# Performance work log

Hardware: AMD Instinct MI355X
Metric: run time of the kernel (lower is better)

## Reference

```python
import math
import jax
import jax.numpy as jnp
from jax import lax

D_MODEL = 1024
BATCH = 8
SEQ = 8192
DEPTH = 2
DEC_BATCH = 16
DEC_SEQ = 16
PAST_LEN = 1024

CHUNK = 64
N_EVEN = (DEPTH + 1) // 2
N_ODD = DEPTH // 2
RMS_EPS = 1e-6
L2_EPS = 1e-6

S5_WIDTH = D_MODEL // 2
S5_GROUP = 16
S5_GROUPS = S5_WIDTH // S5_GROUP
S5_P = 64

GDN_DK = 128
GDN_DV = 128
GDN_HEADS = (D_MODEL - S5_WIDTH) // GDN_DV
GDN_QK = GDN_HEADS * GDN_DK
GDN_V = GDN_HEADS * GDN_DV
GDN_CONV = 4
GDN_CONV_CH = 2 * GDN_QK + GDN_V

OFF_QKV = S5_WIDTH
OFF_Z = OFF_QKV + GDN_CONV_CH
OFF_B = OFF_Z + GDN_V
OFF_A = OFF_B + GDN_HEADS
IN_COLS = OFF_A + GDN_HEADS
D_MIX_AB = S5_WIDTH + GDN_V

SWA_HEADS = 16
SWA_KV_HEADS = 4
SWA_GROUPS = SWA_HEADS // SWA_KV_HEADS
SWA_HEAD_DIM = 64
WINDOW = 128
WIN_CHUNKS = -(-WINDOW // CHUNK)
KV_WIN = min(WINDOW, PAST_LEN)

D_FF = -(-8 * D_MODEL // (3 * 256)) * 256


def rmsnorm(x, w):
    xf = x.astype(jnp.float32)
    y = xf * lax.rsqrt(jnp.mean(xf * xf, axis=-1, keepdims=True) + RMS_EPS)
    return (y * w.astype(jnp.float32)).astype(x.dtype)


def l2norm(x):
    return x * lax.rsqrt(jnp.sum(x * x, axis=-1, keepdims=True) + L2_EPS)


def swiglu(h, w_gate, w_up, w_down):
    return (jax.nn.silu(h @ w_gate) * (h @ w_up)) @ w_down


def s5_mixer(u, x0_re, x0_im, lam_re, lam_im, log_dt, b_re, b_im, c_re, c_im, d, w_glu, b_glu, chunk):
    f32 = jnp.float32
    bsz, L, _ = u.shape
    n = L // chunk
    uf = u.astype(f32).reshape(bsz, L, S5_GROUPS, S5_GROUP)
    lam = lax.complex(lam_re.astype(f32), lam_im.astype(f32))
    dt = jnp.exp(log_dt.astype(f32))[:, None]
    lam_bar = jnp.exp(lam * dt)
    b_bar = ((lam_bar - 1.0) / lam)[..., None] * lax.complex(b_re.astype(f32), b_im.astype(f32))
    c = lax.complex(c_re.astype(f32), c_im.astype(f32))
    a_blk = jnp.broadcast_to(lam_bar, (bsz, chunk, S5_GROUPS, S5_P))

    def combine(e1, e2):
        a1, b1 = e1
        a2, b2 = e2
        return a1 * a2, a2 * b1 + b2

    def step(carry, u_blk):
        bu = jnp.einsum('gpc,btgc->btgp', b_bar, u_blk.astype(jnp.complex64))
        bu = bu.at[:, 0].add(lam_bar * carry)
        _, xs = lax.associative_scan(combine, (a_blk, bu), axis=1)
        y_blk = jnp.einsum('gcp,btgp->btgc', c, xs).real
        return xs[:, -1], y_blk

    x0 = lax.complex(x0_re.astype(f32), x0_im.astype(f32))
    u_blocks = jnp.moveaxis(uf.reshape(bsz, n, chunk, S5_GROUPS, S5_GROUP), 1, 0)
    x_last, y = lax.scan(step, x0, u_blocks)
    y = jnp.moveaxis(y, 0, 1).reshape(bsz, L, S5_GROUPS, S5_GROUP)
    y = y + d.astype(f32).reshape(S5_GROUPS, S5_GROUP) * uf
    y = y.reshape(bsz, L, S5_WIDTH).astype(u.dtype)
    z = jax.nn.gelu(y)
    out = z * jax.nn.sigmoid(z @ w_glu + b_glu)
    return out, x_last.real, x_last.imag


def causal_conv(x, buf, w):
    L = x.shape[1]
    xp = jnp.concatenate([buf.astype(x.dtype), x], axis=1)
    y = xp[:, 0:L] * w[0]
    for j in range(1, GDN_CONV):
        y = y + xp[:, j:j + L] * w[j]
    return y, xp[:, -(GDN_CONV - 1):]


def gated_delta_chunked(q, k, v, g, beta, s0, chunk):
    bsz, L, H, _ = q.shape
    n = L // chunk

    def blk(t):
        t = t.reshape((bsz, n, chunk, H) + t.shape[3:])
        return jnp.moveaxis(t, 3, 1)

    q, k, v, g, beta = blk(q), blk(k), blk(v), blk(g), blk(beta)
    gc = jnp.cumsum(g, axis=-1)
    idx = jnp.arange(chunk)
    incl = idx[:, None] >= idx[None, :]
    strict = idx[:, None] > idx[None, :]
    decay = jnp.exp(jnp.where(incl, gc[..., :, None] - gc[..., None, :], -jnp.inf))
    kb = k * beta[..., None]
    a_mat = jnp.where(strict, jnp.einsum('bhnid,bhnjd->bhnij', kb, k) * decay, 0.0)
    eye = jnp.eye(chunk, dtype=q.dtype)
    t_inv = lax.linalg.triangular_solve(a_mat + eye, jnp.broadcast_to(eye, a_mat.shape),
                                        left_side=True, lower=True, unit_diagonal=True)
    gexp = jnp.exp(gc)[..., None]
    u_val = t_inv @ (v * beta[..., None])
    w_key = t_inv @ (kb * gexp)
    q_dec = q * gexp
    attn = jnp.einsum('bhnid,bhnjd->bhnij', q, k) * decay
    k_dec = k * jnp.exp(gc[..., -1:] - gc)[..., None]
    g_last = jnp.exp(gc[..., -1])

    def step(s, xs):
        u_c, w_c, q_c, a_c, k_c, gl = xs
        v_new = u_c - w_c @ s
        o = q_c @ s + a_c @ v_new
        s = s * gl[..., None, None] + jnp.swapaxes(k_c, -1, -2) @ v_new
        return s, o

    xs = tuple(jnp.moveaxis(t, 2, 0) for t in (u_val, w_key, q_dec, attn, k_dec, g_last))
    s_fin, o = lax.scan(step, s0, xs)
    o = jnp.moveaxis(jnp.moveaxis(o, 0, 2), 1, 3).reshape(bsz, L, H, -1)
    return o, s_fin


def gdn_mixer(qkv, z, b, a, conv_buf, s0, conv_w, a_log, dt_bias, norm_w, chunk):
    f32 = jnp.float32
    bsz, L, _ = qkv.shape
    y, new_buf = causal_conv(qkv, conv_buf, conv_w)
    y = jax.nn.silu(y).astype(f32)
    q = l2norm(y[..., :GDN_QK].reshape(bsz, L, GDN_HEADS, GDN_DK)) * (GDN_DK ** -0.5)
    k = l2norm(y[..., GDN_QK:2 * GDN_QK].reshape(bsz, L, GDN_HEADS, GDN_DK))
    v = y[..., 2 * GDN_QK:].reshape(bsz, L, GDN_HEADS, GDN_DV)
    beta = jax.nn.sigmoid(b.astype(f32))
    g = -jnp.exp(a_log.astype(f32)) * jax.nn.softplus(a.astype(f32) + dt_bias.astype(f32))
    o, s_fin = gated_delta_chunked(q, k, v, g, beta, s0.astype(f32), chunk)
    o = rmsnorm(o, norm_w) * jax.nn.silu(z.astype(f32).reshape(bsz, L, GDN_HEADS, GDN_DV))
    return o.reshape(bsz, L, GDN_V).astype(qkv.dtype), s_fin, new_buf


def mixer_ab(h, x0_re, x0_im, s0, conv_buf, w_in, lam_re, lam_im, log_dt, b_re, b_im, c_re, c_im,
             d, w_glu, b_glu, conv_w, a_log, dt_bias, norm_w, w_out, chunk):
    proj = h @ w_in
    a_out, x_re, x_im = s5_mixer(proj[..., :OFF_QKV], x0_re, x0_im, lam_re, lam_im, log_dt,
                                 b_re, b_im, c_re, c_im, d, w_glu, b_glu, chunk)
    b_out, s_fin, new_buf = gdn_mixer(proj[..., OFF_QKV:OFF_Z], proj[..., OFF_Z:OFF_B],
                                      proj[..., OFF_B:OFF_A], proj[..., OFF_A:IN_COLS],
                                      conv_buf, s0, conv_w, a_log, dt_bias, norm_w, chunk)
    out = jnp.concatenate([a_out, b_out], axis=-1) @ w_out
    return out, x_re, x_im, s_fin, new_buf


def sink_softmax(scores, sinks):
    sk = jnp.broadcast_to(sinks.astype(jnp.float32).reshape(SWA_KV_HEADS, SWA_GROUPS, 1, 1),
                          scores.shape[:-1] + (1,))
    return jax.nn.softmax(jnp.concatenate([scores, sk], axis=-1), axis=-1)[..., :-1]


def swa_prompt(h, wq, wk, wv, sinks, wo):
    bsz, L, _ = h.shape
    n = L // CHUNK
    span = (WIN_CHUNKS + 1) * CHUNK
    q = (h @ wq).reshape(bsz, n, CHUNK, SWA_KV_HEADS, SWA_GROUPS, SWA_HEAD_DIM)
    k = (h @ wk).reshape(bsz, L, SWA_KV_HEADS, SWA_HEAD_DIM)
    v = (h @ wv).reshape(bsz, L, SWA_KV_HEADS, SWA_HEAD_DIM)
    pad = ((0, 0), (WIN_CHUNKS, 0), (0, 0), (0, 0), (0, 0))
    kp = jnp.pad(k.reshape(bsz, n, CHUNK, SWA_KV_HEADS, SWA_HEAD_DIM), pad)
    vp = jnp.pad(v.reshape(bsz, n, CHUNK, SWA_KV_HEADS, SWA_HEAD_DIM), pad)
    kband = jnp.concatenate([kp[:, j:j + n] for j in range(WIN_CHUNKS + 1)], axis=2)
    vband = jnp.concatenate([vp[:, j:j + n] for j in range(WIN_CHUNKS + 1)], axis=2)
    key_chunk = jnp.arange(n)[:, None] - WIN_CHUNKS + jnp.arange(span)[None, :] // CHUNK
    valid = key_chunk >= 0
    scores = jnp.einsum('bnqkgd,bnskd->bnkgqs', q, kband).astype(jnp.float32) * (SWA_HEAD_DIM ** -0.5)
    scores = jnp.where(valid[None, :, None, None, None, :], scores, -1e30)
    p = sink_softmax(scores, sinks).astype(vband.dtype)
    o = jnp.einsum('bnkgqs,bnskd->bnqkgd', p, vband).reshape(bsz, L, SWA_HEADS * SWA_HEAD_DIM)
    return o @ wo, k[:, -KV_WIN:], v[:, -KV_WIN:]


def swa_sample(h, cache_k, cache_v, wq, wk, wv, sinks, wo):
    bsz, L, _ = h.shape
    q = (h @ wq).reshape(bsz, L, SWA_KV_HEADS, SWA_GROUPS, SWA_HEAD_DIM)
    k_new = (h @ wk).reshape(bsz, L, SWA_KV_HEADS, SWA_HEAD_DIM)
    v_new = (h @ wv).reshape(bsz, L, SWA_KV_HEADS, SWA_HEAD_DIM)
    k_all = jnp.concatenate([cache_k.astype(k_new.dtype), k_new], axis=1)
    v_all = jnp.concatenate([cache_v.astype(v_new.dtype), v_new], axis=1)
    scores = jnp.einsum('bqkgd,bskd->bkgqs', q, k_all).astype(jnp.float32) * (SWA_HEAD_DIM ** -0.5)
    p = sink_softmax(scores, sinks).astype(v_all.dtype)
    o = jnp.einsum('bkgqs,bskd->bqkgd', p, v_all).reshape(bsz, L, SWA_HEADS * SWA_HEAD_DIM)
    return o @ wo, k_all[:, -KV_WIN:], v_all[:, -KV_WIN:]


def trunk(x, s5_re, s5_im, gdn_s, gdn_conv, kv_k, kv_v, p, is_prompt):
    chunk = CHUNK if is_prompt else x.shape[1]
    n_re, n_im, n_s, n_conv, n_k, n_v = [], [], [], [], [], []
# ... rest of the reference not shown
```

## Files before the change

kernel.hip:

```cpp
#include <hip/hip_runtime.h>
#include <hip/hip_cooperative_groups.h>
#include <cstdio>
namespace cg = cooperative_groups;

#define LAS __attribute__((address_space(3)))
typedef unsigned short bf16_t;
typedef short bf16x8 __attribute__((ext_vector_type(8)));
typedef short bf16x4 __attribute__((ext_vector_type(4)));
typedef float f32x4 __attribute__((ext_vector_type(4)));
typedef unsigned u32x4 __attribute__((ext_vector_type(4)));
typedef unsigned u32x2 __attribute__((ext_vector_type(2)));

constexpr int TP = 65536;
constexpr int TS = 256;
constexpr int T = TP + TS;
constexpr int DM = 1024;
constexpr int NCH = 4160;
constexpr int CRG = 4352;
constexpr int CRV = 4112;

constexpr size_t al256(size_t x) { return (x + 255) & ~(size_t)255; }
constexpr size_t WS_W1T = 0;
constexpr size_t WS_WGLU = WS_W1T + (size_t)2816 * 1024 * 2;
constexpr size_t WS_WOUT = WS_WGLU + (size_t)512 * 512 * 2;
// ... 124 lines not shown
    PG8_STAGE(PG8_SB(0, 0), cB, voffB); PG8_STAGE(PG8_SB(0, 1), cB + hstepB, voffB); PG8_STAGE(PG8_SA(0, 0), cA, voffA); PG8_STAGE(PG8_SA(0, 1), cA + hstepA, voffA);
    if (wr == 1) PG8_BAR;
    PG8_WAIT_V(2); PG8_BAR;
    PG8_STAGE(PG8_SB(1, 0), cB + kstep, voffB); PG8_STAGE(PG8_SA(1, 0), cA + kstep, voffA); PG8_STAGE(PG8_SB(1, 1), cB + hstepB + kstep, voffB);
    PG8_WAIT_V(6); PG8_BAR;
    for (;;) {
        const bool has_next = S.next(ui + 1, nxt);
        const char* nA = has_next ? (const char*)g.A + (size_t)nxt.pm * tstepA : cA; const char* nB = has_next ? (const char*)g.Bt + (size_t)nxt.pn * tstepB : cB;
        for (int t = 0; t < nt; t += 2) {
            const bool last = (t == nt - 2);
            const char* a1 = cA + (size_t)(t + 1) * kstep;
            const char* a2 = last ? nA : cA + (size_t)(t + 2) * kstep; const char* b2 = last ? nB : cB + (size_t)(t + 2) * kstep;
            const char* a3 = a2 + kstep; const char* b3 = b2 + kstep;
            PG8_LDB(B0, 0, 0); PG8_LDB(B1, 0, 1); PG8_SCHED; PG8_LDA(At, 0, 0); PG8_STAGE(PG8_SA(1, 1), a1 + hstepA, voffA);
            PG8_WAIT_V(8); PG8_WAIT_L(0); PG8_BAR; PG8_MMA(0, 0, At, B0); PG8_MMA(0, 1, At, B1); PG8_BAR; PG8_SCHED;
            PG8_LDA(At, 0, 1); PG8_STAGE(PG8_SB(0, 0), b2, voffB); PG8_STAGE(PG8_SB(0, 1), b2 + hstepB, voffB); PG8_STAGE(PG8_SA(0, 0), a2, voffA);
            PG8_WAIT_V(8); PG8_WAIT_L(0); PG8_BAR; PG8_MMA(1, 0, At, B0); PG8_MMA(1, 1, At, B1); PG8_BAR; PG8_SCHED;
            PG8_LDB(B0, 1, 0); PG8_LDB(B1, 1, 1); PG8_SCHED; PG8_LDA(At, 1, 0); PG8_STAGE(PG8_SA(0, 1), a2 + hstepA, voffA);
            PG8_WAIT_V(8); PG8_WAIT_L(0); PG8_BAR; PG8_MMA(0, 0, At, B0); PG8_MMA(0, 1, At, B1); PG8_BAR; PG8_SCHED;
            PG8_LDA(At, 1, 1); PG8_STAGE(PG8_SB(1, 0), b3, voffB); PG8_STAGE(PG8_SB(1, 1), b3 + hstepB, voffB); PG8_STAGE(PG8_SA(1, 0), a3, voffA);
            PG8_WAIT_V(8); PG8_WAIT_L(0); PG8_BAR; PG8_MMA(1, 0, At, B0); PG8_MMA(1, 1, At, B1); PG8_BAR; PG8_SCHED;
        }
        if (wr == 0) PG8_BAR;
        { int frE = fr, fqE = fq; asm volatile("" : "+v"(frE), "+v"(fqE)); E(acc, cur, wr, wc, frE, fqE); }
        if (!has_next) break;
#pragma unroll
        for (int a = 0; a < 2; ++a)
#pragma unroll
            for (int b = 0; b < 2; ++b)
#pragma unroll
                for (int m = 0; m < 4; ++m)
#pragma unroll
                    for (int n = 0; n < 2; ++n) acc[a][b][m][n] = (f32x4){0.f, 0.f, 0.f, 0.f};
        cur = nxt; cA = nA; cB = nB; ++ui;
        if (wr == 1) PG8_BAR;
    }
    PG8_WAIT_V(0);
    PG8_BAR;
#undef PG8_SA
#undef PG8_SB
#undef PG8_STAGE
#undef PG8_LDA
#undef PG8_LDB
#undef PG8_MMA
#undef PG8_WAIT_V
#undef PG8_WAIT_L
#undef PG8_BAR
// ... 22 lines not shown
                        else if (pn < 8) dst = qkvraw + (size_t)r * 1536 + (c0 - 512);
                        else dst = zg + (size_t)r * 512 + (c0 - 2048);
                        *(u32x4*)dst = w; } } }
    }
};
struct EpiS {
    static constexpr bool PERM = false;
    float* ss;
    __device__ __forceinline__ void operator()(const f32x4 (&acc)[2][2][4][2], const Unit& u, int wr, int wc, int fr, int fq) const {
        const int row0 = u.pm * 256 + wr * 64 + fr, col0 = wc * 32 + 4 * fq;
#pragma unroll
        for (int ai = 0; ai < 2; ++ai)
#pragma unroll
            for (int m = 0; m < 4; ++m) { float* rp = ss + (size_t)(row0 + ai * 128 + m * 16) * 128 + col0;
#pragma unroll
                for (int n = 0; n < 2; ++n) *(f32x4*)(rp + n * 16) = acc[ai][0][m][n]; }
    }
};
struct EpiY {
    static constexpr bool PERM = true;
    const bf16_t* ucat; const float* dvec; bf16_t* zs5;
    __device__ __forceinline__ void operator()(const f32x4 (&acc)[2][2][4][2], const Unit& u, int wr, int wc, int fr, int fq) const {
        const int g = u.pn, crow0 = u.pm * 256 + wr * 64 + fr;
#pragma unroll
        for (int ai = 0; ai < 2; ++ai)
#pragma unroll
            for (int m = 0; m < 4; ++m) { const int crow = crow0 + ai * 128 + m * 16, cr = crow - g * CRG;
                if (cr < CRV) {
#pragma unroll
                    for (int bj = 0; bj < 2; ++bj) { const int n0 = bj * 128 + wc * 32 + 8 * fq, tl = n0 >> 4, cp = n0 & 15;
                        const f32x4 d0 = *(const f32x4*)(dvec + g * 16 + cp), d1 = *(const f32x4*)(dvec + g * 16 + cp + 4);
                        const u32x4 uw = *(const u32x4*)(ucat + (size_t)crow * 384 + n0); f32x4 u0, u1; unpack8(uw, u0, u1);
                        f32x4 y0 = acc[ai][bj][m][0] + d0 * u0, y1 = acc[ai][bj][m][1] + d1 * u1;
#pragma unroll
                        for (int j = 0; j < 4; ++j) { y0[j] = gelu_tanh_f(y0[j]); y1[j] = gelu_tanh_f(y1[j]); }
                        *(u32x4*)(zs5 + (size_t)(cr * 16 + tl) * 512 + g * 16 + cp) = pack8(y0, y1); } }
                asm volatile("" ::: "memory"); }
    }
};
struct EpiGlu {
    static constexpr bool PERM = true;
    const bf16_t* zs5; const float* bglu; bf16_t* mixin;
    __device__ __forceinline__ void operator()(const f32x4 (&acc)[2][2][4][2], const Unit& u, int wr, int wc, int fr, int fq) const {
        const int row0 = u.pm * 256 + wr * 64 + fr;
#pragma unroll
        for (int bj = 0; bj < 2; ++bj) { const int c0 = u.pn * 256 + bj * 128 + wc * 32 + 8 * fq;
            const f32x4 b0 = *(const f32x4*)(bglu + c0), b1 = *(const f32x4*)(bglu + c0 + 4);
#pragma unroll
            for (int ai = 0; ai < 2; ++ai)
#pragma unroll
                for (int m = 0; m < 4; ++m) { const int r = row0 + ai * 128 + m * 16;
                    const u32x4 zw = *(const u32x4*)(zs5 + (size_t)r * 512 + c0); f32x4 z0, z1; unpack8(zw, z0, z1);
                    f32x4 o0, o1;
#pragma unroll
                    for (int j = 0; j < 4; ++j) { o0[j] = z0[j] * sigmoid_f(acc[ai][bj][m][0][j] + b0[j]); o1[j] = z1[j] * sigmoid_f(acc[ai][bj][m][1][j] + b1[j]); }
                    *(u32x4*)(mixin + (size_t)r * 1024 + c0) = pack8(o0, o1); } }
    }
};
struct EpiRes {
    static constexpr bool PERM = false;
    const float* base_p; const float* base_s; bf16_t* xb; float* sumsq;
    __device__ __forceinline__ void operator()(const f32x4 (&acc)[2][2][4][2], const Unit& u, int wr, int wc, int fr, int fq) const {
        const int row0 = u.pm * 256 + wr * 64 + fr, col0 = u.pn * 256 + wc * 32 + 4 * fq;
#pragma unroll
        for (int ai = 0; ai < 2; ++ai)
#pragma unroll
            for (int m = 0; m < 4; ++m) { const int r = row0 + ai * 128 + m * 16; float s = 0.f;
                const float* bp = base_p ? ((r < TP) ? base_p + (size_t)r * 1024 : base_s + (size_t)(r - TP) * 1024) : nullptr;
#pragma unroll
                for (int bj = 0; bj < 2; ++bj)
#pragma unroll
                    for (int n = 0; n < 2; ++n) { const int c = col0 + bj * 128 + n * 16; f32x4 b;
                        if (bp) b = *(const f32x4*)(bp + c);
                        else { const u32x2 bw = *(const u32x2*)(xb + (size_t)r * 1024 + c); b = (f32x4){bflo(bw.x), bfhi(bw.x), bflo(bw.y), bfhi(bw.y)}; }
                        const f32x4 v = b + acc[ai][bj][m][n];
                        u32x2 w; w.x = cvt_pk_bf16(v[0], v[1]); w.y = cvt_pk_bf16(v[2], v[3]); *(u32x2*)(xb + (size_t)r * 1024 + c) = w;
                        s += (v[0] * v[0] + v[1] * v[1]) + (v[2] * v[2] + v[3] * v[3]); }
                s += __shfl_xor(s, 16); s += __shfl_xor(s, 32);
                if (fq == 0) atomicAdd(sumsq + r, s);
                asm volatile("" ::: "memory"); }
    }
};
struct EpiFF {
    static constexpr bool PERM = true;
    const float* sumsq; bf16_t* act;
    __device__ __forceinline__ void operator()(const f32x4 (&acc)[2][2][4][2], const Unit& u, int wr, int wc, int fr, int fq) const {
        const int row0 = u.pm * 256 + wr * 64 + fr, c0 = u.pn * 128 + wc * 32 + 8 * fq;
#pragma unroll
        for (int ai = 0; ai < 2; ++ai)
#pragma unroll
            for (int m = 0; m < 4; ++m) { const int r = row0 + ai * 128 + m * 16; const float rs = rsqrtf(sumsq[r] * (1.0f / 1024.0f) + 1e-6f);
                f32x4 o0, o1;
#pragma unroll
                for (int j = 0; j < 4; ++j) { o0[j] = silu_f(acc[ai][0][m][0][j] * rs) * (acc[ai][1][m][0][j] * rs); o1[j] = silu_f(acc[ai][0][m][1][j] * rs) * (acc[ai][1][m][1][j] * rs); }
                *(u32x4*)(act + (size_t)r * 2816 + c0) = pack8(o0, o1); }
    }
};
struct EpiQKV {
    static constexpr bool PERM = true;
    const float* sumsq; bf16_t* q; bf16_t* kb; bf16_t* vb; float* opk; float* opv; float* osk; float* osv;
    __device__ __forceinline__ void operator()(const f32x4 (&acc)[2][2][4][2], const Unit& u, int wr, int wc, int fr, int fq) const {
        const int row0 = u.pm * 256 + wr * 64 + fr, pn = u.pn;
#pragma unroll
        for (int ai = 0; ai < 2; ++ai)
#pragma unroll
            for (int m = 0; m < 4; ++m) { const int r = row0 + ai * 128 + m * 16; const float rs = rsqrtf(sumsq[r] * (1.0f / 1024.0f) + 1e-6f);
#pragma unroll
                for (int bj = 0; bj < 2; ++bj) { const int cl = bj * 128 + wc * 32 + 8 * fq;
                    if (pn < 4) { const float sc = rs * 0.125f; *(u32x4*)(q + (size_t)r * 1024 + pn * 256 + cl) = pack8(acc[ai][bj][m][0] * sc, acc[ai][bj][m][1] * sc); }
                    else { const f32x4 v0 = acc[ai][bj][m][0] * rs, v1 = acc[ai][bj][m][1] * rs;
                        bf16_t* dst = (pn == 4 ? kb : vb) + (size_t)r * 256 + cl; *(u32x4*)dst = pack8(v0, v1);
                        float* od = nullptr;
                        if (r < TP) { const int t = r & 8191; if (t >= 8064) od = (pn == 4 ? opk : opv) + ((size_t)((r >> 13) * 128 + (t - 8064)) * 256 + cl); }
                        else { const int rr = r - TP; od = (pn == 4 ? osk : osv) + ((size_t)((rr >> 4) * 128 + 112 + (rr & 15)) * 256 + cl); }
                        if (od) { *(f32x4*)od = v0; *(f32x4*)(od + 4) = v1; } } } }
    }
};

struct WDesc { const float* src; int ld, K, N, rowoff, mode; bf16_t* dst; const float* fold; };
__device__ __forceinline__ void wt_tile(const WDesc& d, int tile, LAS float* tl) {
    const int ntn = (d.N + 63) >> 6, kt = tile / ntn, ntile = tile - kt * ntn, k0 = kt * 64, n0 = ntile * 64, tid = ltid();
#pragma unroll
    for (int ps = 0; ps < 8; ++ps) { const int k = ps * 8 + (tid >> 6), n = tid & 63; float v = 0.f;
        if (n0 + n < d.N) v = d.src[(size_t)(k0 + k) * d.ld + n0 + n];
        if (d.fold) v *= d.fold[k0 + k];
        tl[k * 65 + n] = v; }
    __syncthreads();
#pragma unroll
    for (int ps = 0; ps < 8; ++ps) { const int n = ps * 8 + (tid >> 6), k = tid & 63, gn = n0 + n;
        if (gn < d.N) { const int drow = (d.mode ? ((gn >> 7) * 256 + (gn & 127)) : gn) + d.rowoff; d.dst[(size_t)drow * d.K + k0 + k] = f2bf(tl[k * 65 + n]); } }
    __syncthreads();
}

__device__ __forceinline__ void s5_gen_group(KPR p, int g, LAS unsigned char* lds) {
    LAS float* LP = (LAS float*)lds;
    LAS float* BB = LP + 17 * 64 * 2;
    LAS float* KL = BB + 64 * 16 * 2;
    LAS float* CF = KL + 4096;
    const int tid = ltid();
    const float* lam_re = p.in[12]; const float* lam_im = p.in[13]; const float* log_dt = p.in[14];
    const float* b_re = p.in[15]; const float* b_im = p.in[16]; const float* c_re = p.in[17]; const float* c_im = p.in[18];
    bf16_t* kgt = (bf16_t*)(p.ws + WS_KGT) + (size_t)g * 256 * 384; bf16_t* ht = (bf16_t*)(p.ws + WS_HT) + (size_t)g * 256 * 256; float* lp16 = (float*)(p.ws + WS_LP16) + g * 128;
    if (tid < 64) { const int pp = tid; const double dt = exp((double)log_dt[g]); const double lr = (double)lam_re[g * 64 + pp], li = (double)lam_im[g * 64 + pp];
        for (int k = 0; k <= 16; ++k) { const double mg = exp(k * lr * dt), an = k * li * dt; const double cr = mg * cos(an), ci = mg * sin(an);
            LP[(k * 64 + pp) * 2] = (float)cr; LP[(k * 64 + pp) * 2 + 1] = (float)ci;
            if (k == 16) { lp16[pp * 2] = (float)cr; lp16[pp * 2 + 1] = (float)ci; }
            if (k == 1) { const double nr = cr - 1.0, ni = ci, dn = lr * lr + li * li; CF[pp * 2] = (float)((nr * lr + ni * li) / dn); CF[pp * 2 + 1] = (float)((ni * lr - nr * li) / dn); } } }
    __syncthreads();
    for (int e = tid; e < 1024; e += 512) { const int pp = e >> 4; const float br = b_re[(size_t)g * 1024 + e], bi = b_im[(size_t)g * 1024 + e], fr_ = CF[pp * 2], fi_ = CF[pp * 2 + 1];
        BB[e * 2] = fr_ * br - fi_ * bi; BB[e * 2 + 1] = fr_ * bi + fi_ * br; }
    __syncthreads();
    for (int e = tid; e < 4096; e += 512) { const int k = e >> 8, c = (e >> 4) & 15, cp = e & 15; float s = 0.f;
        for (int pp = 0; pp < 64; ++pp) { const float cr = c_re[(size_t)g * 1024 + c * 64 + pp], ci = c_im[(size_t)g * 1024 + c * 64 + pp];
            const float lr = LP[(k * 64 + pp) * 2], li = LP[(k * 64 + pp) * 2 + 1], br = BB[(pp * 16 + cp) * 2], bi = BB[(pp * 16 + cp) * 2 + 1];
            const float mr = lr * br - li * bi, mi = lr * bi + li * br; s += cr * mr - ci * mi; }
        KL[e] = s; }
    __syncthreads();
    for (int e = tid; e < 256 * 384; e += 512) { const int n = e / 384, k = e - n * 384, t = n >> 4, c = n & 15; float v;
        if (k < 256) { const int s = k >> 4, cp = k & 15; v = (s <= t) ? KL[((t - s) * 16 + c) * 16 + cp] : 0.f; }
        else { const int pp = (k - 256) & 63; const float cr = c_re[(size_t)g * 1024 + c * 64 + pp], ci = c_im[(size_t)g * 1024 + c * 64 + pp];
            const float lr = LP[((t + 1) * 64 + pp) * 2], li = LP[((t + 1) * 64 + pp) * 2 + 1];
            v = (k < 320) ? (cr * lr - ci * li) : -(cr * li + ci * lr); }
        kgt[e] = f2bf(v); }
    for (int e = tid; e < 256 * 256; e += 512) { const int n = e >> 8, k = e & 255; float v = 0.f;
        if (n < 128) { const int pp = n & 63, s = k >> 4, cp = k & 15; const float lr = LP[((15 - s) * 64 + pp) * 2], li = LP[((15 - s) * 64 + pp) * 2 + 1], br = BB[(pp * 16 + cp) * 2], bi = BB[(pp * 16 + cp) * 2 + 1];
            v = (n < 64) ? (lr * br - li * bi) : (lr * bi + li * br); }
        ht[e] = f2bf(v); }
    __syncthreads();
}

__device__ __forceinline__ void phase0(KPR p, LAS unsigned char* lds) {
    const int tid = ltid(), G = gridDim.x, bx = blockIdx.x, lane = tid & 63, wid = tid >> 6;
    for (int g = bx; g < 32; g += G) s5_gen_group(p, g, lds);
    {
        const float* nf = p.in[9]; const float* nm = p.in[8];
        const int shift = (bx + G - (32 % G)) % G;
        for (int it = shift; it < 5840; it += G) {
            int t = it; WDesc d;
            if (t < 656) d = WDesc{p.in[11], 2568, 1024, 2568, 0, 0, (bf16_t*)(p.ws + WS_W1T), nullptr};
            else if ((t -= 656) < 64) d = WDesc{p.in[20], 512, 512, 512, 0, 0, (bf16_t*)(p.ws + WS_WGLU), nullptr};
            else if ((t -= 64) < 256) d = WDesc{p.in[26], 1024, 1024, 1024, 0, 0, (bf16_t*)(p.ws + WS_WOUT), nullptr};
            else if ((t -= 256) < 704) d = WDesc{p.in[32], 2816, 1024, 2816, 0, 1, (bf16_t*)(p.ws + WS_WF1_0), nf};
            else if ((t -= 704) < 704) d = WDesc{p.in[33], 2816, 1024, 2816, 128, 1, (bf16_t*)(p.ws + WS_WF1_0), nf};
            else if ((t -= 704) < 704) d = WDesc{p.in[34], 1024, 2816, 1024, 0, 0, (bf16_t*)(p.ws + WS_WFD_0), nullptr};
            else if ((t -= 704) < 256) d = WDesc{p.in[27], 1024, 1024, 1024, 0, 0, (bf16_t*)(p.ws + WS_WQKV), nm + 1024};
            else if ((t -= 256) < 64) d = WDesc{p.in[28], 256, 1024, 256, 1024, 0, (bf16_t*)(p.ws + WS_WQKV), nm + 1024};
            else if ((t -= 64) < 64) d = WDesc{p.in[29], 256, 1024, 256, 1280, 0, (bf16_t*)(p.ws + WS_WQKV), nm + 1024};
            else if ((t -= 64) < 256) d = WDesc{p.in[31], 1024, 1024, 1024, 0, 0, (bf16_t*)(p.ws + WS_WO), nullptr};
            else if ((t -= 256) < 704) d = WDesc{p.in[32] + (size_t)1024 * 2816, 2816, 1024, 2816, 0, 1, (bf16_t*)(p.ws + WS_WF1_1), nf + 1024};
            else if ((t -= 704) < 704) d = WDesc{p.in[33] + (size_t)1024 * 2816, 2816, 1024, 2816, 128, 1, (bf16_t*)(p.ws + WS_WF1_1), nf + 1024};
            else { t -= 704; d = WDesc{p.in[34] + (size_t)2816 * 1024, 1024, 2816, 1024, 0, 0, (bf16_t*)(p.ws + WS_WFD_1), nullptr}; }
            wt_tile(d, t, (LAS float*)lds);
        }
    }
    {
        bf16_t* h0 = (bf16_t*)(p.ws + WS_R1); const float* nw = p.in[8];
        f32x4 wv[4];
#pragma unroll
        for (int i = 0; i < 4; ++i) wv[i] = *(const f32x4*)(nw + lane * 4 + i * 256);
        for (int r = bx * 8 + wid; r < T; r += G * 8) {
            const float* xp = (r < TP) ? p.in[0] + (size_t)r * 1024 : p.in[1] + (size_t)(r - TP) * 1024;
            f32x4 v[4]; float s = 0.f;
#pragma unroll
            for (int i = 0; i < 4; ++i) { v[i] = *(const f32x4*)(xp + lane * 4 + i * 256); s += (v[i][0] * v[i][0] + v[i][1] * v[i][1]) + (v[i][2] * v[i][2] + v[i][3] * v[i][3]); }
#pragma unroll
            for (int o = 32; o >= 1; o >>= 1) s += __shfl_xor(s, o);
            const float rs = rsqrtf(s * (1.0f / 1024.0f) + 1e-6f);
#pragma unroll
            for (int i = 0; i < 4; ++i) { const f32x4 y = v[i] * rs * wv[i]; u32x2 w; w.x = cvt_pk_bf16(y[0], y[1]); w.y = cvt_pk_bf16(y[2], y[3]); *(u32x2*)(h0 + (size_t)r * 1024 + lane * 4 + i * 256) = w; }
        }
    }
    {
        const size_t gt = (size_t)bx * 512 + tid, gs = (size_t)G * 512;
        float* sq = (float*)(p.ws + WS_SUMSQ); for (size_t i = gt; i < (size_t)4 * T; i += gs) sq[i] = 0.f;
        unsigned* wpad = (unsigned*)(p.ws + WS_W1T + (size_t)2568 * 1024 * 2); for (size_t i = gt; i < (size_t)248 * 512; i += gs) wpad[i] = 0u;
        const float* ck = p.in[6]; const float* cv = p.in[7]; float* ok = p.out + O_SK; float* ov = p.out + O_SV;
        for (size_t i = gt; i < (size_t)16 * 112 * 256; i += gs) { const size_t b = i / (112 * 256), rem = i - b * (112 * 256); ok[b * 32768 + rem] = ck[b * 32768 + 4096 + rem]; ov[b * 32768 + rem] = cv[b * 32768 + 4096 + rem]; }
    }
}

struct GdnItem { int b, h, n, rowbase, ntok; bool samp; };
__device__ __forceinline__ GdnItem gdn_decode(int ch) { GdnItem it; it.samp = ch >= 4096;
    if (!it.samp) { it.b = ch >> 9; it.h = (ch >> 7) & 3; it.n = ch & 127; it.rowbase = it.b * 8192 + it.n * 64; it.ntok = 64; } else { const int s = ch - 4096; it.b = s >> 2; it.h = s & 3; it.n = 0; it.rowbase = TP + it.b * 16; it.ntok = 16; }
    return it; }
__device__ __forceinline__ void gdn_s1(KPR p, int ch, LAS unsigned char* buf, int t) {
    const GdnItem it = gdn_decode(ch); const int h = it.h, b = it.b, n = it.n, rowbase = it.rowbase, ntok = it.ntok; const bool samp = it.samp;
    LAS bf16_t* qn = (LAS bf16_t*)buf; LAS bf16_t* kn = qn + 64 * 136; LAS bf16_t* vv = kn + 64 * 136;
    const bf16_t* qkvraw = (const bf16_t*)(p.ws + WS_R2); const float* cw = p.in[22]; const float* cst = p.in[5];
    const int cg = t & 31, t0 = (t >> 5) * 8;
    u32x2 raw[3][11];
#pragma unroll
    for (int part = 0; part < 3; ++part) { const int cbase = part * 512 + h * 128 + cg * 4;
// ... 364 lines not shown
            if (b < 8) p.out[O_PCONV + (size_t)(b * 3 + j) * 1536 + c] = bf2f(R2[(size_t)(b * 8192 + 8189 + j) * 1536 + c]);
            else p.out[O_SCONV + (size_t)((b - 8) * 3 + j) * 1536 + c] = bf2f(R2[(size_t)(TP + (b - 8) * 16 + 13 + j) * 1536 + c]); }
    }
    PHASE_END
    SEAM(2);
    PHASE_BEGIN(3)
    if (IN(3)) { KPR p = *launder_kp();
        for (int it = bx; it < 480; it += G) {
#ifdef REP_SUB
            if (rep_ == 1 && ((REP_SUB == 1) != (it < 128))) continue;
#endif
            if (it < 128) gdn_chain_item(p, it, lds);
            else if (it < 160) s5_scan_prompt(p, it - 128);
            else if (it < 416) gdn_chain_item(p, it - 160 + 128, lds);
            else s5_scan_sample(p, it - 416);
        }
    }
    PHASE_END
    SEAM(3);
    PHASE_BEGIN(4)
    if (IN(4)) { KPR p = *launder_kp();
        { pg8::Gemm g{UCAT, (const bf16_t*)(p.ws + WS_KGT), 384, 384, 384}; pg8::GroupOrder S{G, bx}; EpiY E{UCAT, p.in[19], ZS5}; pg8::gemm_phase(lds, g, S, E); }
        const float* nw = p.in[25];
        { const int l16 = tid & 15; const f32x4 w0 = *(const f32x4*)(nw + l16 * 8), w1 = *(const f32x4*)(nw + l16 * 8 + 4);
          const size_t gstride = ((size_t)G * 512) >> 4;
          for (size_t gi0 = ((size_t)bx * 512 + tid) >> 4; gi0 < (size_t)T * 4; gi0 += 4 * gstride) {
            u32x4 ow[4], zw[4];
#pragma unroll
            for (int q = 0; q < 4; ++q) { const size_t gi = gi0 + q * gstride; if (gi < (size_t)T * 4) { const size_t r = gi >> 2; const int h = (int)(gi & 3);
                ow[q] = *(const u32x4*)(GO + r * 512 + h * 128 + l16 * 8); zw[q] = *(const u32x4*)(ZG + r * 512 + h * 128 + l16 * 8); } else { ow[q] = (u32x4){0u, 0u, 0u, 0u}; zw[q] = ow[q]; } }
#pragma unroll
            for (int q = 0; q < 4; ++q) { const size_t gi = gi0 + q * gstride; const size_t r = gi >> 2; const int h = (int)(gi & 3);
                f32x4 o0, o1, z0, z1; unpack8(ow[q], o0, o1); unpack8(zw[q], z0, z1);
                float s = (o0[0] * o0[0] + o0[1] * o0[1]) + (o0[2] * o0[2] + o0[3] * o0[3]) + (o1[0] * o1[0] + o1[1] * o1[1]) + (o1[2] * o1[2] + o1[3] * o1[3]);
                s += __shfl_xor(s, 1); s += __shfl_xor(s, 2); s += __shfl_xor(s, 4); s += __shfl_xor(s, 8);
                const float rs = rsqrtf(s * (1.0f / 128.0f) + 1e-6f);
                f32x4 y0, y1;
#pragma unroll
                for (int j = 0; j < 4; ++j) { y0[j] = o0[j] * rs * w0[j] * silu_f(z0[j]); y1[j] = o1[j] * rs * w1[j] * silu_f(z1[j]); }
                if (gi < (size_t)T * 4) *(u32x4*)(R1 + r * 1024 + 512 + h * 128 + l16 * 8) = pack8(y0, y1); } } }
    }
    PHASE_END
    SEAM(4);
    PHASE_BEGIN(5)
    if (IN(5)) { KPR p = *launder_kp(); pg8::Gemm g{ZS5, (const bf16_t*)(p.ws + WS_WGLU), 512, 512, 512}; pg8::StaticOrder S; S.init(T, 512, G, bx); EpiGlu E{ZS5, p.in[21], R1}; pg8::gemm_phase(lds, g, S, E); }
    PHASE_END
    SEAM(5);
    PHASE_BEGIN(6)
    if (IN(6)) { KPR p = *launder_kp(); pg8::Gemm g{R1, (const bf16_t*)(p.ws + WS_WOUT), 1024, 1024, 1024}; pg8::StaticOrder S; S.init(T, 1024, G, bx); EpiRes E{p.in[0], p.in[1], XB, SUMSQ}; pg8::gemm_phase(lds, g, S, E); }
    PHASE_END
    SEAM(6);
    PHASE_BEGIN(7)
    if (IN(7)) { KPR p = *launder_kp(); pg8::Gemm g{XB, (const bf16_t*)(p.ws + WS_WF1_0), 1024, 1024, 1024}; pg8::StaticOrder S; S.init(T, 5632, G, bx); EpiFF E{SUMSQ, ACT}; pg8::gemm_phase(lds, g, S, E); }
    PHASE_END
    SEAM(7);
    PHASE_BEGIN(8)
    if (IN(8)) { KPR p = *launder_kp(); pg8::Gemm g{ACT, (const bf16_t*)(p.ws + WS_WFD_0), 2816, 2816, 2816}; pg8::StaticOrder S; S.init(T, 1024, G, bx); EpiRes E{nullptr, nullptr, XB, SUMSQ + T}; pg8::gemm_phase(lds, g, S, E); }
    PHASE_END
    SEAM(8);
    PHASE_BEGIN(9)
    if (IN(9)) { KPR p = *launder_kp(); pg8::Gemm g{XB, (const bf16_t*)(p.ws + WS_WQKV), 1024, 1024, 1024}; pg8::StaticOrder S; S.init(T, 1536, G, bx);
        EpiQKV E{SUMSQ + T, R1, UCAT, UCAT + (size_t)T * 256, p.out + O_PK, p.out + O_PV, p.out + O_SK, p.out + O_SV}; pg8::gemm_phase(lds, g, S, E); }
    PHASE_END
    SEAM(9);
    PHASE_BEGIN(10)
    if (IN(10)) { KPR p = *launder_kp(); for (int it = bx; it < 4160; it += G) attn_item(p, it, lds); }
    PHASE_END
    SEAM(10);
    PHASE_BEGIN(11)
    if (IN(11)) { KPR p = *launder_kp(); pg8::Gemm g{R2, (const bf16_t*)(p.ws + WS_WO), 1024, 1024, 1024}; pg8::StaticOrder S; S.init(T, 1024, G, bx); EpiRes E{nullptr, nullptr, XB, SUMSQ + 2 * T}; pg8::gemm_phase(lds, g, S, E); }
    PHASE_END
    SEAM(11);
    PHASE_BEGIN(12)
    if (IN(12)) { KPR p = *launder_kp(); pg8::Gemm g{XB, (const bf16_t*)(p.ws + WS_WF1_1), 1024, 1024, 1024}; pg8::StaticOrder S; S.init(T, 5632, G, bx); EpiFF E{SUMSQ + 2 * T, ACT}; pg8::gemm_phase(lds, g, S, E); }
    PHASE_END
    SEAM(12);
    PHASE_BEGIN(13)
    if (IN(13)) { KPR p = *launder_kp(); pg8::Gemm g{ACT, (const bf16_t*)(p.ws + WS_WFD_1), 2816, 2816, 2816}; pg8::StaticOrder S; S.init(T, 1024, G, bx); EpiRes E{nullptr, nullptr, XB, SUMSQ + 3 * T}; pg8::gemm_phase(lds, g, S, E); }
    PHASE_END
    SEAM(13);
    PHASE_BEGIN(14)
    if (IN(14)) { KPR p = *launder_kp();
        const int lane = tid & 63, wid = tid >> 6; const float* nw = p.in[10]; const float* sq = SUMSQ + 3 * T;
        f32x4 wv[4];
#pragma unroll
        for (int i = 0; i < 4; ++i) wv[i] = *(const f32x4*)(nw + lane * 4 + i * 256);
        for (int r = bx * 8 + wid; r < T; r += G * 8) { const float rs = rsqrtf(sq[r] * (1.0f / 1024.0f) + 1e-6f); float* xp = p.out + (size_t)r * 1024; const bf16_t* xs = XB + (size_t)r * 1024;
#pragma unroll
            for (int i = 0; i < 4; ++i) { const u32x2 bw = *(const u32x2*)(xs + lane * 4 + i * 256); const f32x4 v = (f32x4){bflo(bw.x), bfhi(bw.x), bflo(bw.y), bfhi(bw.y)}; *(f32x4*)(xp + lane * 4 + i * 256) = v * rs * wv[i]; } }
    }
    PHASE_END
#undef IN
#undef SEAM
}

extern "C" void kernel_launch(void* const* d_in, const int* in_sizes, int n_in, void* d_out, int out_size, void* d_ws, size_t ws_size, hipStream_t stream) {
    static int grid_blocks = 0;
    if (!grid_blocks) {
        int dev = 0, cus = 0, per_cu = 0;
        hipGetDevice(&dev);
        hipDeviceGetAttribute(&cus, hipDeviceAttributeMultiprocessorCount, dev);
        hipFuncSetAttribute((const void*)fwd_kernel, hipFuncAttributeMaxDynamicSharedMemorySize, LDS_BYTES);
        hipOccupancyMaxActiveBlocksPerMultiprocessor(&per_cu, (const void*)fwd_kernel, 512, LDS_BYTES);
        if (per_cu < 1) per_cu = 1;
        grid_blocks = cus * per_cu;
        if (ws_size < WS_END) fprintf(stderr, "kernel_launch: workspace too small: %zu < %zu\n", ws_size, (size_t)WS_END);
    }
    hipMemsetAsync((unsigned char*)d_ws + WS_BAR, 0, 256, stream);
    Params p{};
    for (int i = 0; i < 35; ++i) p.in[i] = (const float*)d_in[i];
    p.out = (float*)d_out; p.ws = (unsigned char*)d_ws; p.ph_lo = 0; p.ph_hi = PH_HI;
    void* args[] = {&p};
// ... 4 lines not shown
```

Before: 4.722 ms.

## Batch global loads ahead of compute in GEMM epilogues and row-norm phases

Several epilogues (S5 output, residual add, FFN and QKV norm scaling) now issue all their global loads for a group of rows before doing any arithmetic. The residual epilogue becomes a template so the f32-versus-bf16 base choice is fixed at compile time. The first RMSNorm and the final norm phase process four rows per wave per iteration, and the S5 kernel-build step stages C into LDS instead of rereading global memory inside the inner loop. The lane indices passed to the epilogue are recomputed from the thread id rather than forced into registers. The aim is more memory-level parallelism and fewer redundant loads, at the cost of higher register pressure that could reduce occupancy or cause spills in the persistent kernel.

```diff
diff --git a/kernel.hip b/kernel.hip
--- a/kernel.hip
+++ b/kernel.hip
@@ -170,7 +170,7 @@
             PG8_WAIT_V(8); PG8_WAIT_L(0); PG8_BAR; PG8_MMA(1, 0, At, B0); PG8_MMA(1, 1, At, B1); PG8_BAR; PG8_SCHED;
         }
         if (wr == 0) PG8_BAR;
-        { int frE = fr, fqE = fq; asm volatile("" : "+v"(frE), "+v"(fqE)); E(acc, cur, wr, wc, frE, fqE); }
+        { const int lE = ltid() & 63; E(acc, cur, wr, wc, lE & 15, lE >> 4); }
         if (!has_next) break;
 #pragma unroll
         for (int a = 0; a < 2; ++a)
@@ -239,20 +239,27 @@
     const bf16_t* ucat; const float* dvec; bf16_t* zs5;
     __device__ __forceinline__ void operator()(const f32x4 (&acc)[2][2][4][2], const Unit& u, int wr, int wc, int fr, int fq) const {
         const int g = u.pn, crow0 = u.pm * 256 + wr * 64 + fr;
-#pragma unroll
-        for (int ai = 0; ai < 2; ++ai)
+        f32x4 dd[2][2];
+#pragma unroll
+        for (int bj = 0; bj < 2; ++bj) { const int cp = (bj * 128 + wc * 32 + 8 * fq) & 15; dd[bj][0] = *(const f32x4*)(dvec + g * 16 + cp); dd[bj][1] = *(const f32x4*)(dvec + g * 16 + cp + 4); }
+#pragma unroll
+        for (int ai = 0; ai < 2; ++ai) {
+            u32x4 uw[4][2];
+#pragma unroll
+            for (int m = 0; m < 4; ++m) { const int crow = crow0 + ai * 128 + m * 16, cr = crow - g * CRG;
+#pragma unroll
+                for (int bj = 0; bj < 2; ++bj) { const int n0 = bj * 128 + wc * 32 + 8 * fq; uw[m][bj] = (u32x4){0u, 0u, 0u, 0u}; if (cr < CRV) uw[m][bj] = *(const u32x4*)(ucat + (size_t)crow * 384 + n0); } }
 #pragma unroll
             for (int m = 0; m < 4; ++m) { const int crow = crow0 + ai * 128 + m * 16, cr = crow - g * CRG;
                 if (cr < CRV) {
 #pragma unroll
                     for (int bj = 0; bj < 2; ++bj) { const int n0 = bj * 128 + wc * 32 + 8 * fq, tl = n0 >> 4, cp = n0 & 15;
-                        const f32x4 d0 = *(const f32x4*)(dvec + g * 16 + cp), d1 = *(const f32x4*)(dvec + g * 16 + cp + 4);
-                        const u32x4 uw = *(const u32x4*)(ucat + (size_t)crow * 384 + n0); f32x4 u0, u1; unpack8(uw, u0, u1);
-                        f32x4 y0 = acc[ai][bj][m][0] + d0 * u0, y1 = acc[ai][bj][m][1] + d1 * u1;
+                        f32x4 u0, u1; unpack8(uw[m][bj], u0, u1);
+                        f32x4 y0 = acc[ai][bj][m][0] + dd[bj][0] * u0, y1 = acc[ai][bj][m][1] + dd[bj][1] * u1;
 #pragma unroll
                         for (int j = 0; j < 4; ++j) { y0[j] = gelu_tanh_f(y0[j]); y1[j] = gelu_tanh_f(y1[j]); }
-                        *(u32x4*)(zs5 + (size_t)(cr * 16 + tl) * 512 + g * 16 + cp) = pack8(y0, y1); } }
-                asm volatile("" ::: "memory"); }
+                        *(u32x4*)(zs5 + (size_t)(cr * 16 + tl) * 512 + g * 16 + cp) = pack8(y0, y1); } } }
+            asm volatile("" ::: "memory"); }
     }
 };
 struct EpiGlu {
@@ -274,27 +281,36 @@
                     *(u32x4*)(mixin + (size_t)r * 1024 + c0) = pack8(o0, o1); } }
     }
 };
-struct EpiRes {
+template <bool F32BASE> struct EpiRes {
     static constexpr bool PERM = false;
     const float* base_p; const float* base_s; bf16_t* xb; float* sumsq;
     __device__ __forceinline__ void operator()(const f32x4 (&acc)[2][2][4][2], const Unit& u, int wr, int wc, int fr, int fq) const {
         const int row0 = u.pm * 256 + wr * 64 + fr, col0 = u.pn * 256 + wc * 32 + 4 * fq;
+        constexpr int MB = F32BASE ? 2 : 4;
 #pragma unroll
         for (int ai = 0; ai < 2; ++ai)
 #pragma unroll
-            for (int m = 0; m < 4; ++m) { const int r = row0 + ai * 128 + m * 16; float s = 0.f;
-                const float* bp = base_p ? ((r < TP) ? base_p + (size_t)r * 1024 : base_s + (size_t)(r - TP) * 1024) : nullptr;
-#pragma unroll
-                for (int bj = 0; bj < 2; ++bj)
-#pragma unroll
-                    for (int n = 0; n < 2; ++n) { const int c = col0 + bj * 128 + n * 16; f32x4 b;
-                        if (bp) b = *(const f32x4*)(bp + c);
-                        else { const u32x2 bw = *(const u32x2*)(xb + (size_t)r * 1024 + c); b = (f32x4){bflo(bw.x), bfhi(bw.x), bflo(bw.y), bfhi(bw.y)}; }
-                        const f32x4 v = b + acc[ai][bj][m][n];
-                        u32x2 w; w.x = cvt_pk_bf16(v[0], v[1]); w.y = cvt_pk_bf16(v[2], v[3]); *(u32x2*)(xb + (size_t)r * 1024 + c) = w;
-                        s += (v[0] * v[0] + v[1] * v[1]) + (v[2] * v[2] + v[3] * v[3]); }
-                s += __shfl_xor(s, 16); s += __shfl_xor(s, 32);
-                if (fq == 0) atomicAdd(sumsq + r, s);
+            for (int m0 = 0; m0 < 4; m0 += MB) {
+                f32x4 b[MB][2][2];
+#pragma unroll
+                for (int mm = 0; mm < MB; ++mm) { const int r = row0 + ai * 128 + (m0 + mm) * 16;
+                    const float* bp = F32BASE ? ((r < TP) ? base_p + (size_t)r * 1024 : base_s + (size_t)(r - TP) * 1024) : nullptr;
+#pragma unroll
+                    for (int bj = 0; bj < 2; ++bj)
+#pragma unroll
+                        for (int n = 0; n < 2; ++n) { const int c = col0 + bj * 128 + n * 16;
+                            if (F32BASE) b[mm][bj][n] = *(const f32x4*)(bp + c);
+                            else { const u32x2 bw = *(const u32x2*)(xb + (size_t)r * 1024 + c); b[mm][bj][n] = (f32x4){bflo(bw.x), bfhi(bw.x), bflo(bw.y), bfhi(bw.y)}; } } }
+#pragma unroll
+                for (int mm = 0; mm < MB; ++mm) { const int m = m0 + mm, r = row0 + ai * 128 + m * 16; float s = 0.f;
+#pragma unroll
+                    for (int bj = 0; bj < 2; ++bj)
+#pragma unroll
+                        for (int n = 0; n < 2; ++n) { const int c = col0 + bj * 128 + n * 16; const f32x4 v = b[mm][bj][n] + acc[ai][bj][m][n];
+                            u32x2 w; w.x = cvt_pk_bf16(v[0], v[1]); w.y = cvt_pk_bf16(v[2], v[3]); *(u32x2*)(xb + (size_t)r * 1024 + c) = w;
+                            s += (v[0] * v[0] + v[1] * v[1]) + (v[2] * v[2] + v[3] * v[3]); }
+                    s += __shfl_xor(s, 16); s += __shfl_xor(s, 32);
+                    if (fq == 0) atomicAdd(sumsq + r, s); }
                 asm volatile("" ::: "memory"); }
     }
 };
@@ -303,10 +319,15 @@
     const float* sumsq; bf16_t* act;
     __device__ __forceinline__ void operator()(const f32x4 (&acc)[2][2][4][2], const Unit& u, int wr, int wc, int fr, int fq) const {
         const int row0 = u.pm * 256 + wr * 64 + fr, c0 = u.pn * 128 + wc * 32 + 8 * fq;
+        float rsv[2][4];
 #pragma unroll
         for (int ai = 0; ai < 2; ++ai)
 #pragma unroll
-            for (int m = 0; m < 4; ++m) { const int r = row0 + ai * 128 + m * 16; const float rs = rsqrtf(sumsq[r] * (1.0f / 1024.0f) + 1e-6f);
+            for (int m = 0; m < 4; ++m) rsv[ai][m] = sumsq[row0 + ai * 128 + m * 16];
+#pragma unroll
+        for (int ai = 0; ai < 2; ++ai)
+#pragma unroll
+            for (int m = 0; m < 4; ++m) { const int r = row0 + ai * 128 + m * 16; const float rs = rsqrtf(rsv[ai][m] * (1.0f / 1024.0f) + 1e-6f);
                 f32x4 o0, o1;
 #pragma unroll
                 for (int j = 0; j < 4; ++j) { o0[j] = silu_f(acc[ai][0][m][0][j] * rs) * (acc[ai][1][m][0][j] * rs); o1[j] = silu_f(acc[ai][0][m][1][j] * rs) * (acc[ai][1][m][1][j] * rs); }
@@ -318,10 +339,15 @@
     const float* sumsq; bf16_t* q; bf16_t* kb; bf16_t* vb; float* opk; float* opv; float* osk; float* osv;
     __device__ __forceinline__ void operator()(const f32x4 (&acc)[2][2][4][2], const Unit& u, int wr, int wc, int fr, int fq) const {
         const int row0 = u.pm * 256 + wr * 64 + fr, pn = u.pn;
+        float rsv[2][4];
 #pragma unroll
         for (int ai = 0; ai < 2; ++ai)
 #pragma unroll
-            for (int m = 0; m < 4; ++m) { const int r = row0 + ai * 128 + m * 16; const float rs = rsqrtf(sumsq[r] * (1.0f / 1024.0f) + 1e-6f);
+            for (int m = 0; m < 4; ++m) rsv[ai][m] = sumsq[row0 + ai * 128 + m * 16];
+#pragma unroll
+        for (int ai = 0; ai < 2; ++ai)
+#pragma unroll
+            for (int m = 0; m < 4; ++m) { const int r = row0 + ai * 128 + m * 16; const float rs = rsqrtf(rsv[ai][m] * (1.0f / 1024.0f) + 1e-6f);
 #pragma unroll
                 for (int bj = 0; bj < 2; ++bj) { const int cl = bj * 128 + wc * 32 + 8 * fq;
                     if (pn < 4) { const float sc = rs * 0.125f; *(u32x4*)(q + (size_t)r * 1024 + pn * 256 + cl) = pack8(acc[ai][bj][m][0] * sc, acc[ai][bj][m][1] * sc); }
@@ -354,6 +380,7 @@
     LAS float* BB = LP + 17 * 64 * 2;
     LAS float* KL = BB + 64 * 16 * 2;
     LAS float* CF = KL + 4096;
+    LAS float* CR = CF + 128; LAS float* CI = CR + 1024;
     const int tid = ltid();
     const float* lam_re = p.in[12]; const float* lam_im = p.in[13]; const float* log_dt = p.in[14];
     const float* b_re = p.in[15]; const float* b_im = p.in[16]; const float* c_re = p.in[17]; const float* c_im = p.in[18];
@@ -364,18 +391,20 @@
             if (k == 16) { lp16[pp * 2] = (float)cr; lp16[pp * 2 + 1] = (float)ci; }
             if (k == 1) { const double nr = cr - 1.0, ni = ci, dn = lr * lr + li * li; CF[pp * 2] = (float)((nr * lr + ni * li) / dn); CF[pp * 2 + 1] = (float)((ni * lr - nr * li) / dn); } } }
     __syncthreads();
+    for (int e = tid; e < 1024; e += 512) { CR[e] = c_re[(size_t)g * 1024 + e]; CI[e] = c_im[(size_t)g * 1024 + e]; }
     for (int e = tid; e < 1024; e += 512) { const int pp = e >> 4; const float br = b_re[(size_t)g * 1024 + e], bi = b_im[(size_t)g * 1024 + e], fr_ = CF[pp * 2], fi_ = CF[pp * 2 + 1];
         BB[e * 2] = fr_ * br - fi_ * bi; BB[e * 2 + 1] = fr_ * bi + fi_ * br; }
     __syncthreads();
     for (int e = tid; e < 4096; e += 512) { const int k = e >> 8, c = (e >> 4) & 15, cp = e & 15; float s = 0.f;
-        for (int pp = 0; pp < 64; ++pp) { const float cr = c_re[(size_t)g * 1024 + c * 64 + pp], ci = c_im[(size_t)g * 1024 + c * 64 + pp];
+#pragma unroll 8
+        for (int pp = 0; pp < 64; ++pp) { const float cr = CR[c * 64 + pp], ci = CI[c * 64 + pp];
             const float lr = LP[(k * 64 + pp) * 2], li = LP[(k * 64 + pp) * 2 + 1], br = BB[(pp * 16 + cp) * 2], bi = BB[(pp * 16 + cp) * 2 + 1];
             const float mr = lr * br - li * bi, mi = lr * bi + li * br; s += cr * mr - ci * mi; }
         KL[e] = s; }
     __syncthreads();
     for (int e = tid; e < 256 * 384; e += 512) { const int n = e / 384, k = e - n * 384, t = n >> 4, c = n & 15; float v;
         if (k < 256) { const int s = k >> 4, cp = k & 15; v = (s <= t) ? KL[((t - s) * 16 + c) * 16 + cp] : 0.f; }
-        else { const int pp = (k - 256) & 63; const float cr = c_re[(size_t)g * 1024 + c * 64 + pp], ci = c_im[(size_t)g * 1024 + c * 64 + pp];
+        else { const int pp = (k - 256) & 63; const float cr = CR[c * 64 + pp], ci = CI[c * 64 + pp];
             const float lr = LP[((t + 1) * 64 + pp) * 2], li = LP[((t + 1) * 64 + pp) * 2 + 1];
             v = (k < 320) ? (cr * lr - ci * li) : -(cr * li + ci * lr); }
         kgt[e] = f2bf(v); }
@@ -415,16 +444,24 @@
         f32x4 wv[4];
 #pragma unroll
         for (int i = 0; i < 4; ++i) wv[i] = *(const f32x4*)(nw + lane * 4 + i * 256);
-        for (int r = bx * 8 + wid; r < T; r += G * 8) {
-            const float* xp = (r < TP) ? p.in[0] + (size_t)r * 1024 : p.in[1] + (size_t)(r - TP) * 1024;
-            f32x4 v[4]; float s = 0.f;
-#pragma unroll
-            for (int i = 0; i < 4; ++i) { v[i] = *(const f32x4*)(xp + lane * 4 + i * 256); s += (v[i][0] * v[i][0] + v[i][1] * v[i][1]) + (v[i][2] * v[i][2] + v[i][3] * v[i][3]); }
-#pragma unroll
-            for (int o = 32; o >= 1; o >>= 1) s += __shfl_xor(s, o);
-            const float rs = rsqrtf(s * (1.0f / 1024.0f) + 1e-6f);
-#pragma unroll
-            for (int i = 0; i < 4; ++i) { const f32x4 y = v[i] * rs * wv[i]; u32x2 w; w.x = cvt_pk_bf16(y[0], y[1]); w.y = cvt_pk_bf16(y[2], y[3]); *(u32x2*)(h0 + (size_t)r * 1024 + lane * 4 + i * 256) = w; }
+        for (int r0 = bx * 8 + wid; r0 < T; r0 += G * 8 * 4) {
+            f32x4 v[4][4];
+#pragma unroll
+            for (int q = 0; q < 4; ++q) { const int r = r0 + q * G * 8; if (r < T) { const float* xp = (r < TP) ? p.in[0] + (size_t)r * 1024 : p.in[1] + (size_t)(r - TP) * 1024;
+#pragma unroll
+                for (int i = 0; i < 4; ++i) v[q][i] = *(const f32x4*)(xp + lane * 4 + i * 256); } else {
+#pragma unroll
+                for (int i = 0; i < 4; ++i) v[q][i] = (f32x4){0.f, 0.f, 0.f, 0.f}; } }
+#pragma unroll
+            for (int q = 0; q < 4; ++q) { const int r = r0 + q * G * 8; float s = 0.f;
+#pragma unroll
+                for (int i = 0; i < 4; ++i) s += (v[q][i][0] * v[q][i][0] + v[q][i][1] * v[q][i][1]) + (v[q][i][2] * v[q][i][2] + v[q][i][3] * v[q][i][3]);
+#pragma unroll
+                for (int o = 32; o >= 1; o >>= 1) s += __shfl_xor(s, o);
+                const float rs = rsqrtf(s * (1.0f / 1024.0f) + 1e-6f);
+                if (r < T) {
+#pragma unroll
+                    for (int i = 0; i < 4; ++i) { const f32x4 y = v[q][i] * rs * wv[i]; u32x2 w; w.x = cvt_pk_bf16(y[0], y[1]); w.y = cvt_pk_bf16(y[2], y[3]); *(u32x2*)(h0 + (size_t)r * 1024 + lane * 4 + i * 256) = w; } } }
         }
     }
     {
@@ -835,9 +872,9 @@
     if (IN(4)) { KPR p = *launder_kp();
         { pg8::Gemm g{UCAT, (const bf16_t*)(p.ws + WS_KGT), 384, 384, 384}; pg8::GroupOrder S{G, bx}; EpiY E{UCAT, p.in[19], ZS5}; pg8::gemm_phase(lds, g, S, E); }
         const float* nw = p.in[25];
-        { const int l16 = tid & 15; const f32x4 w0 = *(const f32x4*)(nw + l16 * 8), w1 = *(const f32x4*)(nw + l16 * 8 + 4);
+        { const int tl_ = ltid(); const int l16 = tl_ & 15; const f32x4 w0 = *(const f32x4*)(nw + l16 * 8), w1 = *(const f32x4*)(nw + l16 * 8 + 4);
           const size_t gstride = ((size_t)G * 512) >> 4;
-          for (size_t gi0 = ((size_t)bx * 512 + tid) >> 4; gi0 < (size_t)T * 4; gi0 += 4 * gstride) {
+          for (size_t gi0 = ((size_t)bx * 512 + tl_) >> 4; gi0 < (size_t)T * 4; gi0 += 4 * gstride) {
             u32x4 ow[4], zw[4];
 #pragma unroll
             for (int q = 0; q < 4; ++q) { const size_t gi = gi0 + q * gstride; if (gi < (size_t)T * 4) { const size_t r = gi >> 2; const int h = (int)(gi & 3);
@@ -860,7 +897,7 @@
     PHASE_END
     SEAM(5);
     PHASE_BEGIN(6)
-    if (IN(6)) { KPR p = *launder_kp(); pg8::Gemm g{R1, (const bf16_t*)(p.ws + WS_WOUT), 1024, 1024, 1024}; pg8::StaticOrder S; S.init(T, 1024, G, bx); EpiRes E{p.in[0], p.in[1], XB, SUMSQ}; pg8::gemm_phase(lds, g, S, E); }
+    if (IN(6)) { KPR p = *launder_kp(); pg8::Gemm g{R1, (const bf16_t*)(p.ws + WS_WOUT), 1024, 1024, 1024}; pg8::StaticOrder S; S.init(T, 1024, G, bx); EpiRes<true> E{p.in[0], p.in[1], XB, SUMSQ}; pg8::gemm_phase(lds, g, S, E); }
     PHASE_END
     SEAM(6);
     PHASE_BEGIN(7)
@@ -868,7 +905,7 @@
     PHASE_END
     SEAM(7);
     PHASE_BEGIN(8)
-    if (IN(8)) { KPR p = *launder_kp(); pg8::Gemm g{ACT, (const bf16_t*)(p.ws + WS_WFD_0), 2816, 2816, 2816}; pg8::StaticOrder S; S.init(T, 1024, G, bx); EpiRes E{nullptr, nullptr, XB, SUMSQ + T}; pg8::gemm_phase(lds, g, S, E); }
+    if (IN(8)) { KPR p = *launder_kp(); pg8::Gemm g{ACT, (const bf16_t*)(p.ws + WS_WFD_0), 2816, 2816, 2816}; pg8::StaticOrder S; S.init(T, 1024, G, bx); EpiRes<false> E{nullptr, nullptr, XB, SUMSQ + T}; pg8::gemm_phase(lds, g, S, E); }
     PHASE_END
     SEAM(8);
     PHASE_BEGIN(9)
@@ -881,7 +918,7 @@
     PHASE_END
     SEAM(10);
     PHASE_BEGIN(11)
-    if (IN(11)) { KPR p = *launder_kp(); pg8::Gemm g{R2, (const bf16_t*)(p.ws + WS_WO), 1024, 1024, 1024}; pg8::StaticOrder S; S.init(T, 1024, G, bx); EpiRes E{nullptr, nullptr, XB, SUMSQ + 2 * T}; pg8::gemm_phase(lds, g, S, E); }
+    if (IN(11)) { KPR p = *launder_kp(); pg8::Gemm g{R2, (const bf16_t*)(p.ws + WS_WO), 1024, 1024, 1024}; pg8::StaticOrder S; S.init(T, 1024, G, bx); EpiRes<false> E{nullptr, nullptr, XB, SUMSQ + 2 * T}; pg8::gemm_phase(lds, g, S, E); }
     PHASE_END
     SEAM(11);
     PHASE_BEGIN(12)
@@ -889,18 +926,29 @@
     PHASE_END
     SEAM(12);
     PHASE_BEGIN(13)
-    if (IN(13)) { KPR p = *launder_kp(); pg8::Gemm g{ACT, (const bf16_t*)(p.ws + WS_WFD_1), 2816, 2816, 2816}; pg8::StaticOrder S; S.init(T, 1024, G, bx); EpiRes E{nullptr, nullptr, XB, SUMSQ + 3 * T}; pg8::gemm_phase(lds, g, S, E); }
+    if (IN(13)) { KPR p = *launder_kp(); pg8::Gemm g{ACT, (const bf16_t*)(p.ws + WS_WFD_1), 2816, 2816, 2816}; pg8::StaticOrder S; S.init(T, 1024, G, bx); EpiRes<false> E{nullptr, nullptr, XB, SUMSQ + 3 * T}; pg8::gemm_phase(lds, g, S, E); }
     PHASE_END
     SEAM(13);
     PHASE_BEGIN(14)
     if (IN(14)) { KPR p = *launder_kp();
-        const int lane = tid & 63, wid = tid >> 6; const float* nw = p.in[10]; const float* sq = SUMSQ + 3 * T;
+        const int tl_ = ltid(); const int lane = tl_ & 63, wid = tl_ >> 6; const float* nw = p.in[10]; const float* sq = SUMSQ + 3 * T;
         f32x4 wv[4];
 #pragma unroll
         for (int i = 0; i < 4; ++i) wv[i] = *(const f32x4*)(nw + lane * 4 + i * 256);
-        for (int r = bx * 8 + wid; r < T; r += G * 8) { const float rs = rsqrtf(sq[r] * (1.0f / 1024.0f) + 1e-6f); float* xp = p.out + (size_t)r * 1024; const bf16_t* xs = XB + (size_t)r * 1024;
-#pragma unroll
-            for (int i = 0; i < 4; ++i) { const u32x2 bw = *(const u32x2*)(xs + lane * 4 + i * 256); const f32x4 v = (f32x4){bflo(bw.x), bfhi(bw.x), bflo(bw.y), bfhi(bw.y)}; *(f32x4*)(xp + lane * 4 + i * 256) = v * rs * wv[i]; } }
+        for (int r0 = bx * 8 + wid; r0 < T; r0 += G * 8 * 4) {
+            u32x2 bw[4][4]; float rs[4];
+#pragma unroll
+            for (int q = 0; q < 4; ++q) { const int r = r0 + q * G * 8; rs[q] = 0.f;
+#pragma unroll
+                for (int i = 0; i < 4; ++i) bw[q][i] = (u32x2){0u, 0u};
+                if (r < T) { rs[q] = sq[r]; const bf16_t* xs = XB + (size_t)r * 1024;
+#pragma unroll
+                    for (int i = 0; i < 4; ++i) bw[q][i] = *(const u32x2*)(xs + lane * 4 + i * 256); } }
+#pragma unroll
+            for (int q = 0; q < 4; ++q) { const int r = r0 + q * G * 8; if (r < T) { const float sc = rsqrtf(rs[q] * (1.0f / 1024.0f) + 1e-6f); float* xp = p.out + (size_t)r * 1024;
+#pragma unroll
+                for (int i = 0; i < 4; ++i) { const f32x4 v = (f32x4){bflo(bw[q][i].x), bfhi(bw[q][i].x), bflo(bw[q][i].y), bfhi(bw[q][i].y)}; *(f32x4*)(xp + lane * 4 + i * 256) = v * sc * wv[i]; } } }
+        }
     }
     PHASE_END
 #undef IN
```

Result: no change. 4.651 ms (-1.5%).
